# Kernel tuning notes

Measured on AMD Instinct MI355X. Metric: run time of the kernel, lower is better.

The kernel has to match this reference:

```python
import math
import jax, jax.numpy as jnp
from jax import lax

D_MODEL = 4096
BATCH = 1
SEQ = 8192
DEPTH = 1
DEC_BATCH = 128
DEC_SEQ = 4
PAST_LEN = 8192

MIX_WIDTH = D_MODEL
GLA_WIDTH = MIX_WIDTH // 2
SWA_WIDTH = MIX_WIDTH - GLA_WIDTH
GLA_HEADS = 4
GLA_DV = GLA_WIDTH // GLA_HEADS
GLA_DK = GLA_DV // 2
GLA_QK = GLA_HEADS * GLA_DK
GLA_LR = 16
GLA_TAU = 16.0
GLA_CHUNK = 64
HEAD_DIM = 128
SWA_HEADS = SWA_WIDTH // HEAD_DIM
SWA_KV_HEADS = 4
SWA_GROUP = SWA_HEADS // SWA_KV_HEADS
SWA_Q = SWA_HEADS * HEAD_DIM
SWA_KV = SWA_KV_HEADS * HEAD_DIM
WINDOW = 128
D_FF = 256 * ((8 * D_MODEL // 3 + 255) // 256)
CONV_W = 3
NORM_EPS = 1e-6
NEG_INF = -1e30
IN_SIZES = (GLA_QK, GLA_QK, GLA_WIDTH, GLA_WIDTH, GLA_LR, SWA_Q, SWA_KV, SWA_KV)
IN_WIDTH = sum(IN_SIZES)


def rmsnorm(x, g):
    xf = x.astype(jnp.float32)
    y = xf * lax.rsqrt(jnp.mean(xf * xf, axis=-1, keepdims=True) + NORM_EPS)
    return (y * g.astype(jnp.float32)).astype(x.dtype)


def alibi_slopes():
    return jnp.exp2(-8.0 * jnp.arange(1, SWA_HEADS + 1, dtype=jnp.float32) / SWA_HEADS)


def gla_chunked(q, k, v, log_a, s0):
    B, L, H, dk = q.shape
    dv = v.shape[-1]
    C = math.gcd(L, GLA_CHUNK)
    NC = L // C
    f32 = jnp.float32
    q = q.astype(f32).reshape(B, NC, C, H, dk)
    k = k.astype(f32).reshape(B, NC, C, H, dk)
    v = v.astype(f32).reshape(B, NC, C, H, dv)
    b = jnp.cumsum(log_a.astype(f32).reshape(B, NC, C, H, dk), axis=2)
    qg = q * jnp.exp(b)
    kg = k * jnp.exp(-b)
    causal = jnp.tril(jnp.ones((C, C), dtype=bool))
    A = jnp.einsum('bnthk,bnshk->bnhts', qg, kg)
    A = jnp.where(causal, A, 0.0)
    o_intra = jnp.einsum('bnhts,bnshv->bnthv', A, v)
    b_last = b[:, :, -1]
    kd = k * jnp.exp(b_last[:, :, None] - b)
    dS = jnp.einsum('bnshk,bnshv->bnhkv', kd, v)
    decay = jnp.exp(b_last)

    def step(S, xs):
        qg_n, dS_n, dec_n = xs
        o_n = jnp.einsum('bthk,bhkv->bthv', qg_n, S)
        S = dec_n[..., None] * S + dS_n
        return S, o_n

    xs = (jnp.moveaxis(qg, 1, 0), jnp.moveaxis(dS, 1, 0), jnp.moveaxis(decay, 1, 0))
    s_final, o_inter = lax.scan(step, s0.astype(f32), xs)
    o = o_intra + jnp.moveaxis(o_inter, 0, 1)
    return o.reshape(B, L, H, dv), s_final.astype(s0.dtype)


def sink_attention(q, k, v, dist, valid, sinks):
    slopes = alibi_slopes().reshape(SWA_KV_HEADS, SWA_GROUP)
    s = jnp.einsum('bnqhgd,bnkhd->bnhgqk', q, k,
                   preferred_element_type=jnp.float32) * (HEAD_DIM ** -0.5)
    s = s - slopes[None, None, :, :, None, None] * dist[None, :, None, None]
    s = jnp.where(valid[None, :, None, None], s, NEG_INF)
    sink = jnp.broadcast_to(
        sinks.astype(jnp.float32).reshape(SWA_KV_HEADS, SWA_GROUP)[None, None, :, :, None, None],
        s.shape[:-1] + (1,))
    p = jax.nn.softmax(jnp.concatenate([s, sink], axis=-1), axis=-1)[..., :-1]
    return jnp.einsum('bnhgqk,bnkhd->bnqhgd', p.astype(v.dtype), v)


def swa_prompt(q, k, v, sinks):
    B, L = q.shape[:2]
    W = WINDOW
    NB = L // W
    qb = q.reshape(B, NB, W, SWA_KV_HEADS, SWA_GROUP, HEAD_DIM)
    pad = jnp.zeros((B, W, SWA_KV_HEADS, HEAD_DIM), k.dtype)
    def band(t):
        prev = jnp.concatenate([pad, t], axis=1)[:, :L].reshape(B, NB, W, SWA_KV_HEADS, HEAD_DIM)
        cur = t.reshape(B, NB, W, SWA_KV_HEADS, HEAD_DIM)
        return jnp.concatenate([prev, cur], axis=2)
    kb, vb = band(k), band(v)
    blk = jnp.arange(NB)[:, None, None]
    q_pos = blk * W + jnp.arange(W)[None, :, None]
    k_pos = (blk - 1) * W + jnp.arange(2 * W)[None, None, :]
    d = q_pos - k_pos
    valid = (d >= 0) & (d <= WINDOW) & (k_pos >= 0)
    o = sink_attention(qb, kb, vb, d.astype(jnp.float32), valid, sinks)
    return o.reshape(B, L, SWA_KV_HEADS, SWA_GROUP, HEAD_DIM)


def swa_sample(q, k, v, k_buf, v_buf, sinks):
    L = q.shape[1]
    wb = k_buf.shape[1]
    kc = jnp.concatenate([k_buf.astype(k.dtype), k], axis=1)
    vc = jnp.concatenate([v_buf.astype(v.dtype), v], axis=1)
    k_pos = PAST_LEN - wb + jnp.arange(wb + L)
    q_pos = PAST_LEN + jnp.arange(L)
    d = (q_pos[:, None] - k_pos[None, :])[None]
    valid = (d >= 0) & (d <= WINDOW) & (k_pos[None, None, :] >= 0)
    o = sink_attention(q[:, None], kc[:, None], vc[:, None], d.astype(jnp.float32), valid, sinks)
    return o[:, 0], kc[:, -wb:], vc[:, -wb:]


def trunk_layer(x, c, lp, s0, kv_buf, conv_buf):
    (w_ada, b_ada, g_norm, w_in, w_a_up, b_a, g_gla, swa_sinks,
     w_o, w_up, w_conv, b_conv, w_down) = lp
    B, L, _ = x.shape
    mod = jax.nn.silu(c) @ w_ada + b_ada
    sh1, sc1, gt1, sh2, sc2, gt2 = jnp.split(mod, 6, axis=-1)

    h = rmsnorm(x, g_norm[0]) * (1.0 + sc1[:, None]) + sh1[:, None]
    proj = h @ w_in
    offs = []
    acc = 0
    for sz in IN_SIZES[:-1]:
        acc += sz
        offs.append(acc)
    gq, gk, gv, gr, ga, sq, sk, sv = jnp.split(proj, offs, axis=-1)

    log_a = jax.nn.log_sigmoid((ga @ w_a_up + b_a).astype(jnp.float32)) / GLA_TAU
    o_gla, s_new = gla_chunked(
        gq.reshape(B, L, GLA_HEADS, GLA_DK) * (GLA_DK ** -0.5),
        gk.reshape(B, L, GLA_HEADS, GLA_DK),
        gv.reshape(B, L, GLA_HEADS, GLA_DV),
        log_a.reshape(B, L, GLA_HEADS, GLA_DK), s0)
    o_gla = rmsnorm(o_gla, g_gla) * jax.nn.silu(gr.reshape(B, L, GLA_HEADS, GLA_DV))

    q = sq.reshape(B, L, SWA_KV_HEADS, SWA_GROUP, HEAD_DIM)
    k = sk.reshape(B, L, SWA_KV_HEADS, HEAD_DIM)
    v = sv.reshape(B, L, SWA_KV_HEADS, HEAD_DIM)
    if kv_buf is None:
        o_swa = swa_prompt(q, k, v, swa_sinks)
        wp = min(WINDOW, L)
        kb_new, vb_new = k[:, L - wp:], v[:, L - wp:]
    else:
        o_swa, kb_new, vb_new = swa_sample(q, k, v, kv_buf[0], kv_buf[1], swa_sinks)

    mix = jnp.concatenate([o_gla.reshape(B, L, GLA_WIDTH).astype(x.dtype),
                           o_swa.reshape(B, L, SWA_WIDTH).astype(x.dtype)], axis=-1)
    x = x + gt1[:, None] * (mix @ w_o)

    h2 = rmsnorm(x, g_norm[1]) * (1.0 + sc2[:, None]) + sh2[:, None]
    u = h2 @ w_up
    ue = jnp.concatenate([conv_buf.astype(u.dtype), u], axis=1)
    uc = b_conv
    for j in range(CONV_W):
        uc = uc + w_conv[j] * ue[:, j:j + L]
    gate, val = jnp.split(uc, 2, axis=-1)
    x = x + gt2[:, None] * ((jax.nn.silu(gate) * val) @ w_down)
    conv_new = ue[:, -(CONV_W - 1):]
    return x, s_new, kb_new, vb_new, conv_new


def setup_inputs(seed: int = 0) -> dict:
    key = jax.random.key(seed)
    ks = jax.random.split(key, 32)
    nrm = lambda k, shape, s: jax.random.normal(k, shape, jnp.float32) * s
    wb = min(WINDOW, PAST_LEN)
    F2 = 2 * D_FF
    return {
        "x_prompt": nrm(ks[0], (BATCH, SEQ, D_MODEL), 1.0),
        "x_sample": nrm(ks[1], (DEC_BATCH, DEC_SEQ, D_MODEL), 1.0),
        "c_prompt": nrm(ks[2], (BATCH, D_MODEL), 1.0),
        "c_sample": nrm(ks[3], (DEC_BATCH, D_MODEL), 1.0),
        "state_gla": nrm(ks[4], (DEPTH, DEC_BATCH, GLA_HEADS, GLA_DK, GLA_DV), 0.5),
        "state_swa_k": nrm(ks[5], (DEPTH, DEC_BATCH, wb, SWA_KV_HEADS, HEAD_DIM), 1.0),
        "state_swa_v": nrm(ks[6], (DEPTH, DEC_BATCH, wb, SWA_KV_HEADS, HEAD_DIM), 1.0),
        "state_ffn_conv": nrm(ks[7], (DEPTH, DEC_BATCH, CONV_W - 1, F2), 1.0),
        "w_ada": nrm(ks[8], (DEPTH, D_MODEL, 6 * D_MODEL), D_MODEL ** -0.5),
        "b_ada": nrm(ks[9], (DEPTH, 6 * D_MODEL), 0.02),
        "g_norm": 1.0 + nrm(ks[10], (DEPTH, 2, D_MODEL), 0.02),
        "w_in": nrm(ks[11], (DEPTH, D_MODEL, IN_WIDTH), D_MODEL ** -0.5),
        "w_a_up": nrm(ks[12], (DEPTH, GLA_LR, GLA_QK), GLA_LR ** -0.5),
        "b_a": nrm(ks[13], (DEPTH, GLA_QK), 0.1),
        "g_gla": 1.0 + nrm(ks[14], (DEPTH, GLA_DV), 0.02),
        "swa_sinks": nrm(ks[15], (DEPTH, SWA_HEADS), 0.5),
        "w_o": nrm(ks[16], (DEPTH, MIX_WIDTH, D_MODEL), MIX_WIDTH ** -0.5),
        "w_up": nrm(ks[17], (DEPTH, D_MODEL, F2), D_MODEL ** -0.5),
        "w_conv": nrm(ks[18], (DEPTH, CONV_W, F2), CONV_W ** -0.5),
        "b_conv": nrm(ks[19], (DEPTH, F2), 0.02),
        "w_down": nrm(ks[20], (DEPTH, D_FF, D_MODEL), D_FF ** -0.5),
        "g_final": 1.0 + nrm(ks[21], (D_MODEL,), 0.02),
    }


def reference(x_prompt, x_sample, c_prompt, c_sample, state_gla, state_swa_k, state_swa_v,
              state_ffn_conv, w_ada, b_ada, g_norm, w_in, w_a_up, b_a, g_gla, swa_sinks,
              w_o, w_up, w_conv, b_conv, w_down, g_final):
    yp, ys = x_prompt, x_sample
    Bp = x_prompt.shape[0]
    gla_p, kp, vp, cp = [], [], [], []
    gla_s, kss, vss, cs = [], [], [], []
    for l in range(DEPTH):
        lp = (w_ada[l], b_ada[l], g_norm[l], w_in[l], w_a_up[l], b_a[l], g_gla[l],
              swa_sinks[l], w_o[l], w_up[l], w_conv[l], b_conv[l], w_down[l])
        s0_p = jnp.zeros((Bp, GLA_HEADS, GLA_DK, GLA_DV), state_gla.dtype)
        conv0_p = jnp.zeros((Bp, CONV_W - 1, 2 * D_FF), state_ffn_conv.dtype)
        yp, s_p, k_p, v_p, c_p = trunk_layer(yp, c_prompt, lp, s0_p, None, conv0_p)
        ys, s_s, k_s, v_s, c_s = trunk_layer(ys, c_sample, lp, state_gla[l],
                                             (state_swa_k[l], state_swa_v[l]), state_ffn_conv[l])
        gla_p.append(s_p); kp.append(k_p); vp.append(v_p); cp.append(c_p)
        gla_s.append(s_s); kss.append(k_s); vss.append(v_s); cs.append(c_s)
    y_prompt = rmsnorm(yp, g_final)
    y_sample = rmsnorm(ys, g_final)
    return (y_prompt, y_sample,
            jnp.stack(gla_p), jnp.stack(kp), jnp.stack(vp), jnp.stack(cp),
            jnp.stack(gla_s), jnp.stack(kss), jnp.stack(vss), jnp.stack(cs))
```

## Files before the change

kernel.hip:

```cpp
#include <hip/hip_runtime.h>
#include <cstdio>
#include <cstdint>
namespace pg8 {
#define PG8_LAS __attribute__((address_space(3)))
typedef unsigned short bf16_t;
typedef short bf16x8 __attribute__((ext_vector_type(8)));
typedef float f32x4 __attribute__((ext_vector_type(4)));
typedef unsigned u32x4 __attribute__((ext_vector_type(4)));
constexpr int BM = 256, BK = 64, HALF = 128, HTB = HALF * BK * 2  , STAGE_BYTES = 8 * HTB, NXCD = 8, WGM = 8;

__host__ __device__ __forceinline__ int lds_byte(int r, int c) { const int st = (r >> 4) * 2 + (c >> 5), rr = r & 15, cc = c & 31, ob = rr * 64 + cc * 2; return st * 1024 + (ob ^ (((ob >> 9) & 1) << 5)); }
__host__ __device__ __forceinline__ void stage_rc(int b, int& R, int& C) { const int st = b / 1024, sb = b % 1024, swz = sb ^ (((sb >> 9) & 1) << 5); R = (st >> 1) * 16 + swz / 64; C = (st & 1) * 32 + (swz % 64) / 2; }
__host__ __device__ __forceinline__ int perm32(int rho) { const int n = rho >> 4, i = rho & 15; return 8 * (i >> 2) + 4 * n + (i & 3); }

struct Unit { int pm, pn, kt0, nt; };
struct Gemm { const bf16_t* A; const bf16_t* Bt; int M, N, K; };

struct StaticOrder {
    int nM, nN, nwg, G, c, ntk;
    __host__ __device__ void init(int M, int N, int G_, int c_, int K) { nM = M / BM; nN = N / BM; nwg = nM * nN; G = G_; c = c_; ntk = K / BK; }
    __host__ __device__ bool next(int i, Unit& u) const {
        const long L = (long)i * G + c; if (L >= nwg) return false;
        int wgid = (int)L; { const int q = nwg / NXCD, r = nwg % NXCD, xcd = wgid % NXCD, off = wgid / NXCD; wgid = (xcd < r ? xcd * (q + 1) : r * (q + 1) + (xcd - r) * q) + off; }
        const int nig = WGM * nN, gid = wgid / nig, fm = gid * WGM, gsz = (nM - fm) < WGM ? (nM - fm) : WGM;
// ... 218 lines not shown
#undef PG8_LDB
#undef PG8_MMA
#undef PG8_WAIT_V
#undef PG8_WAIT_L
#undef PG8_BAR
#undef PG8_SCHED
}
}

constexpr int NWAVES = 8;
constexpr int D = 4096, TP = 8192, TS = 512, MROWS = TP + TS, DB = 128, DSQ = 4;
constexpr int NIN = 9232, NINP = 9472, F2 = 22016, FF = 11008, NMOD = 24576;
constexpr int PC_GQ = 0, PC_GK = 1024, PC_GV = 2048, PC_GR = 4096, PC_SQ = 6144, PC_SK = 8192, PC_SV = 8704, PC_GA = 9216;
constexpr float NORM_EPS = 1e-6f;
constexpr size_t MiB = 1u << 20;
constexpr size_t WS_CTL = 0, CTL_ZERO_BYTES = 65536;
constexpr size_t WS_CS = 1 * MiB;
constexpr size_t WS_MOD = 3 * MiB;
constexpr size_t WS_WIN = 27 * MiB;
constexpr size_t WS_WO = 101 * MiB;
constexpr size_t WS_WUP = 133 * MiB;
constexpr size_t WS_WDN = 305 * MiB;
constexpr size_t WS_X1 = 391 * MiB;
constexpr size_t WS_X2 = 459 * MiB;
constexpr size_t WS_H = 527 * MiB;
constexpr size_t WS_MIX = 595 * MiB;
constexpr size_t WS_BIG = 663 * MiB;
constexpr size_t WS_WADA = WS_BIG;
constexpr size_t WS_PROJ = 855 * MiB;
constexpr size_t WS_CHK = 1013 * MiB;
constexpr size_t WS_VTF = 1046 * MiB;
constexpr size_t WS_OIA = 1078 * MiB;
constexpr size_t WS_SPF = 1142 * MiB;
constexpr size_t WS_U = WS_BIG;
constexpr size_t WS_G = 1029 * MiB;
constexpr size_t WS_SLAB = 1212 * MiB;
constexpr size_t WS_END = 1276 * MiB;
static_assert(WS_U + (size_t)MROWS * F2 * 2 <= WS_G && WS_G + (size_t)MROWS * FF * 2 <= WS_SLAB && WS_PROJ + (size_t)MROWS * NINP * 2 <= WS_CHK && WS_CHK + 512 * 66560 <= WS_VTF && WS_VTF + 32 * MiB <= WS_OIA && WS_WADA + (size_t)NMOD * D * 2 <= WS_PROJ, "ws map");
constexpr int CW_WORK = 64, CW_WORK4 = 128, CW_WORK5 = 192;
constexpr int CW_BAR = 4096;
constexpr size_t O_Y = 0, O_GLA_P = 35651584, O_K_P = 36175872, O_V_P = 36241408, O_CONV_P = 36306944, O_GLA_S = 36350976, O_K_S = 103459840, O_V_S = 111848448, O_CONV_S = 120237056, O_END = 125873152;
constexpr int LDS_BYTES = 147456, LDS_SCR = 1024;

#define GAS __attribute__((address_space(1)))
#define LAS __attribute__((address_space(3)))
#define DI __device__ __forceinline__
typedef unsigned short bf16;
typedef unsigned u32x4 __attribute__((ext_vector_type(4)));
typedef unsigned u32x2 __attribute__((ext_vector_type(2)));
typedef float f32x4 __attribute__((ext_vector_type(4)));
typedef short bf16x8 __attribute__((ext_vector_type(8)));
typedef short bf16x4 __attribute__((ext_vector_type(4)));
#define LDS_WAIT() asm volatile("s_waitcnt lgkmcnt(0)" ::: "memory")
#define VM_WAIT() asm volatile("s_waitcnt vmcnt(0)" ::: "memory")
#define MFMA16(a, b, c) __builtin_amdgcn_mfma_f32_16x16x32_bf16((a), (b), (c), 0, 0, 0)
DI int opq(int x) { asm volatile("" : "+v"(x)); return x; }
DI float bf2f(unsigned v) { return __uint_as_float(v << 16); }
DI float bflo(unsigned w) { return __uint_as_float(w << 16); }
DI float bfhi(unsigned w) { return __uint_as_float(w & 0xffff0000u); }
DI unsigned pkbf(float lo, float hi) { return pg8::cvt_pk_bf16(lo, hi); }
DI float wave_sum(float v) {
#pragma unroll
    for (int o = 1; o < 64; o <<= 1) v += __shfl_xor(v, o);
    return v;
}
DI float silu_f(float x) { return x / (1.0f + __expf(-x)); }
DI float logsig16(float z) { return (fminf(z, 0.0f) - __logf(1.0f + __expf(-fabsf(z)))) * 0.0625f; }
#define XB_TMO      128
#define XB_XCNT(j)  (256  + 64 * (j))
#define XB_XSUB(j)  (1280 + 64 * (j))
#define XB_XGEN(j)  (2304 + 64 * (j))
// ... 61 lines not shown
    __syncthreads();
}

struct Args { const float* in[22]; float* out; unsigned char* ws; int ph_lo, ph_hi, li, pad; };
enum { I_XP = 0, I_XS, I_CP, I_CS, I_SGLA, I_SK, I_SV, I_SCONV, I_WADA, I_BADA, I_GNORM, I_WIN, I_WAUP, I_BA, I_GGLA, I_SINK, I_WO, I_WUP, I_WCONV, I_BCONV, I_WDN, I_GFIN };

DI size_t wt_off(int nrow, int K, int k) {
    const int nl = nrow & 127, c = nl & 31, rho = 16 * ((c >> 2) & 1) + 4 * (c >> 3) + (c & 3);
    return ((size_t)(nrow >> 7) * (K >> 6) + (k >> 6)) * 16384 + pg8::lds_byte((nl & ~31) + rho, k & 63);
}
DI void tr_item(const float* __restrict__ W, int ldw, int k0, int nsrc0, int nvalid, bf16* __restrict__ WT, int ldt, int ndst0, LAS unsigned char* scr, int lane) {
    const int rg = lane >> 4, c4 = lane & 15;
    f32x4 v[4][4];
    const bool ok = (4 * c4) < nvalid;
#pragma unroll
    for (int kq = 0; kq < 4; ++kq)
#pragma unroll
        for (int j = 0; j < 4; ++j) {
            if (ok) v[kq][j] = *(const f32x4*)(W + (size_t)(k0 + 16 * kq + 4 * rg + j) * ldw + nsrc0 + 4 * c4);
            else v[kq][j] = (f32x4){0.f, 0.f, 0.f, 0.f};
        }
    const int x = 2 * (c4 & 7);
#pragma unroll
    for (int kq = 0; kq < 4; ++kq)
#pragma unroll
        for (int jn = 0; jn < 4; ++jn) {
            u32x2 w; w.x = pkbf(v[kq][0][jn], v[kq][1][jn]); w.y = pkbf(v[kq][2][jn], v[kq][3][jn]);
            const int g = 4 * kq + rg, n = 4 * c4 + jn;
            *(LAS u32x2*)(scr + n * 128 + ((g ^ x) * 8)) = w;
        }
    LDS_WAIT();
#pragma unroll
    for (int i = 0; i < 8; ++i) {
        const int sub0 = ((ndst0 & 127) >> 4) * 2048, b = sub0 + i * 1024 + lane * 16; int R, C; pg8::stage_rc(b, R, C);
        const int n = (R & ~31) + pg8::perm32(R & 31) - (ndst0 & 127), kc = C >> 3, xx = 2 * ((n >> 2) & 7);
        const u32x4 w = *(const LAS u32x4*)(scr + n * 128 + (((2 * kc) ^ xx) * 8));
        *(u32x4*)((unsigned char*)WT + ((size_t)(ndst0 >> 7) * (ldt >> 6) + (k0 >> 6)) * 16384 + b) = w;
    }
    LDS_WAIT();
}
DI void tr_load(f32x4 (&v)[4][4], const float* __restrict__ W, int ldw, int k0, int nsrc0, int lane) {
    const int rg = lane >> 4, c4 = lane & 15;
#pragma unroll
    for (int kq = 0; kq < 4; ++kq)
#pragma unroll
        for (int j = 0; j < 4; ++j) v[kq][j] = *(const f32x4*)(W + (size_t)(k0 + 16 * kq + 4 * rg + j) * ldw + nsrc0 + 4 * c4);
}
DI void tr_emit(const f32x4 (&v)[4][4], bf16* __restrict__ WT, int ldt, int k0, int ndst0, LAS unsigned char* scr, int lane) {
    const int rg = lane >> 4, c4 = lane & 15, x = 2 * (c4 & 7);
#pragma unroll
    for (int kq = 0; kq < 4; ++kq)
#pragma unroll
        for (int jn = 0; jn < 4; ++jn) {
            u32x2 w; w.x = pkbf(v[kq][0][jn], v[kq][1][jn]); w.y = pkbf(v[kq][2][jn], v[kq][3][jn]);
            const int g = 4 * kq + rg, n = 4 * c4 + jn;
            *(LAS u32x2*)(scr + n * 128 + ((g ^ x) * 8)) = w;
        }
    LDS_WAIT();
#pragma unroll
    for (int i = 0; i < 8; ++i) {
        const int sub0 = ((ndst0 & 127) >> 4) * 2048, b = sub0 + i * 1024 + lane * 16; int R, C; pg8::stage_rc(b, R, C);
        const int n = (R & ~31) + pg8::perm32(R & 31) - (ndst0 & 127), kc = C >> 3, xx = 2 * ((n >> 2) & 7);
        const u32x4 w = *(const LAS u32x4*)(scr + n * 128 + (((2 * kc) ^ xx) * 8));
        *(u32x4*)((unsigned char*)WT + ((size_t)(ndst0 >> 7) * (ldt >> 6) + (k0 >> 6)) * 16384 + b) = w;
    }
    LDS_WAIT();
}
DI void tr_plain2(const float* W, int K, int N, bf16* WT, int itA, int itB, LAS unsigned char* scr, int lane) {
    const int nb = N / 64, kA = itA / nb, nA = itA % nb, kB = itB / nb, nB = itB % nb;
    f32x4 va[4][4], vb[4][4];
    tr_load(va, W, N, 64 * kA, 64 * nA, lane); tr_load(vb, W, N, 64 * kB, 64 * nB, lane);
    tr_emit(va, WT, K, 64 * kA, 64 * nA, scr, lane); tr_emit(vb, WT, K, 64 * kB, 64 * nB, scr, lane);
}
DI void tr_plain(const float* W, int K, int N, bf16* WT, int it, LAS unsigned char* scr, int lane) {
    const int nb = N / 64, kb = it / nb, n = it % nb;
    tr_item(W, N, 64 * kb, 64 * n, 64, WT, K, 64 * n, scr, lane);
}
DI void tr_win(const float* W, bf16* WT, int it, LAS unsigned char* scr, int lane) {
    constexpr int nb = NINP / 64;
    const int kb = it / nb, n = it % nb;
    int nsrc0, nvalid;
    if (n < 96) { nsrc0 = 64 * n; nvalid = 64; }
    else if (n < 144) { nsrc0 = 64 * n + 16; nvalid = 64; }
    else if (n == 144) { nsrc0 = 6144; nvalid = 16; }
    else { nsrc0 = 0; nvalid = 0; }
    tr_item(W, NIN, 64 * kb, nsrc0, nvalid, WT, D, 64 * n, scr, lane);
}

constexpr int AD_CS_PITCH = 144, AD_CS_BYTES = 144 * AD_CS_PITCH, AD_IMG = 2 * AD_CS_BYTES, AD_IMG_PITCH = 144, AD_IMG_BYTES = 16 * AD_IMG_PITCH;
DI void adaln_block(int item0, const float* c_sample, const float* c_prompt, const float* W, const float* bias, float* MOD, LAS unsigned char* scr, int tid) {
    const int wave = tid >> 6, lane = tid & 63, l15 = lane & 15, quad = lane >> 4;
    const int n0 = 16 * (item0 + wave);
    LAS unsigned char* img = scr + AD_IMG + wave * AD_IMG_BYTES;
    for (int i = tid; i < 2 * 15 * (AD_CS_PITCH / 16); i += 512) { const int b = i / (15 * (AD_CS_PITCH / 16)), j = i % (15 * (AD_CS_PITCH / 16));
        *(LAS u32x4*)(scr + b * AD_CS_BYTES + 129 * AD_CS_PITCH + j * 16) = (u32x4){0u, 0u, 0u, 0u}; }
    f32x4 acc[9];
#pragma unroll
    for (int m = 0; m < 9; ++m) acc[m] = (f32x4){0.f, 0.f, 0.f, 0.f};
    const int rg = lane >> 2, c4 = lane & 3;
    const float* wp = W + (size_t)(4 * rg) * NMOD + n0 + 4 * c4;
    f32x4 wa[4], wb[4];
#pragma unroll
    for (int j = 0; j < 4; ++j) { wa[j] = __builtin_nontemporal_load((const f32x4*)(wp + (size_t)j * NMOD)); wb[j] = __builtin_nontemporal_load((const f32x4*)(wp + (size_t)(64 + j) * NMOD)); }
    f32x4 cv[5];
#define AD_CLOAD(s) do { _Pragma("unroll") for (int t = 0; t < 5; ++t) { int i = tid + 512 * t; i = i < 129 * 16 ? i : 129 * 16 - 1; const int m = i >> 4, q = i & 15; \
// ... 584 lines not shown
    for (int mt = 0; mt < 4; ++mt) {
        const bf16* op = OIA + (row0 + 16 * mt + l15) * 2048 + h * 512 + 64 * wave + 4 * quad;
        float s = 0.f;
#pragma unroll
        for (int vt = 0; vt < 4; ++vt) { acc[vt][mt] += ld4(op + 16 * vt); const f32x4 o = acc[vt][mt]; s += (o.x * o.x + o.y * o.y) + (o.z * o.z + o.w * o.w); }
        s += __shfl_xor(s, 16); s += __shfl_xor(s, 32);
        ss[mt] = s;
        if (quad == 0) red[wave * 64 + 16 * mt + l15] = s;
    }
    __syncthreads();
#pragma unroll
    for (int mt = 0; mt < 4; ++mt) {
        float tot = 0.f;
#pragma unroll
        for (int w = 0; w < 8; ++w) tot += red[w * 64 + 16 * mt + l15];
        const float rstd = 1.0f / sqrtf(tot * (1.0f / 512.0f) + NORM_EPS);
        const size_t row = row0 + 16 * mt + l15;
#pragma unroll
        for (int vt = 0; vt < 4; ++vt) {
            const int col = h * 512 + 64 * wave + 16 * vt + 4 * quad;
            const f32x4 gg = *(const f32x4*)(g_gla + 64 * wave + 16 * vt + 4 * quad);
            const u32x2 gr = *(const u32x2*)(PROJ + row * NINP + PC_GR + col);
            const f32x4 r4 = (f32x4){silu_f(bflo(gr.x)), silu_f(bfhi(gr.x)), silu_f(bflo(gr.y)), silu_f(bfhi(gr.y))};
            const f32x4 y = (acc[vt][mt] * rstd) * gg * r4;
            u32x2 w; w.x = pkbf(y.x, y.y); w.y = pkbf(y.z, y.w);
            *(u32x2*)(MIX + row * D + col) = w;
        }
    }
    (void)ss;
    __syncthreads();
}

struct CRow { f32x4 g[2], v[2]; };
DI CRow crow_bf16(const bf16* p) { const u32x4 a = *(const u32x4*)p, c = *(const u32x4*)(p + FF); CRow r;
    r.g[0] = (f32x4){bflo(a.x), bfhi(a.x), bflo(a.y), bfhi(a.y)}; r.g[1] = (f32x4){bflo(a.z), bfhi(a.z), bflo(a.w), bfhi(a.w)};
    r.v[0] = (f32x4){bflo(c.x), bfhi(c.x), bflo(c.y), bfhi(c.y)}; r.v[1] = (f32x4){bflo(c.z), bfhi(c.z), bflo(c.w), bfhi(c.w)}; return r; }
DI CRow crow_f32(const float* p) { CRow r; r.g[0] = *(const f32x4*)p; r.g[1] = *(const f32x4*)(p + 4); r.v[0] = *(const f32x4*)(p + FF); r.v[1] = *(const f32x4*)(p + FF + 4); return r; }
DI CRow crow_zero() { CRow r; r.g[0] = r.g[1] = r.v[0] = r.v[1] = (f32x4){0.f, 0.f, 0.f, 0.f}; return r; }
DI void conv_seq(int strip, int row0, int nrows, const bf16* U, const void* h2, const void* h1, bool hb16, const float* wc, const float* bc, bf16* G, float* o0, int or0, float* o1, int or1, int lane) {
    const int f = 512 * strip + 8 * lane;
    if (f >= FF) return;
    f32x4 wg[3][2], wv[3][2], bg[2], bv[2];
#pragma unroll
    for (int hh = 0; hh < 2; ++hh) {
#pragma unroll
        for (int j = 0; j < 3; ++j) { wg[j][hh] = *(const f32x4*)(wc + (size_t)j * F2 + f + 4 * hh); wv[j][hh] = *(const f32x4*)(wc + (size_t)j * F2 + FF + f + 4 * hh); }
        bg[hh] = *(const f32x4*)(bc + f + 4 * hh); bv[hh] = *(const f32x4*)(bc + FF + f + 4 * hh);
    }
    CRow p2 = h2 ? (hb16 ? crow_bf16((const bf16*)h2 + f) : crow_f32((const float*)h2 + f)) : crow_zero();
    CRow p1 = h1 ? (hb16 ? crow_bf16((const bf16*)h1 + f) : crow_f32((const float*)h1 + f)) : crow_zero();
#pragma unroll 1
    for (int i0 = 0; i0 < nrows; i0 += 4) {
        CRow cu[4];
#pragma unroll
        for (int i = 0; i < 4; ++i) cu[i] = crow_bf16(U + (size_t)(row0 + i0 + i) * F2 + f);
#pragma unroll
        for (int i = 0; i < 4; ++i) {
            const int r = row0 + i0 + i;
            u32x4 w; unsigned* wp = (unsigned*)&w;
#pragma unroll
            for (int hh = 0; hh < 2; ++hh) {
                const f32x4 g = bg[hh] + wg[0][hh] * p2.g[hh] + wg[1][hh] * p1.g[hh] + wg[2][hh] * cu[i].g[hh];
                const f32x4 v = bv[hh] + wv[0][hh] * p2.v[hh] + wv[1][hh] * p1.v[hh] + wv[2][hh] * cu[i].v[hh];
                wp[2 * hh] = pkbf(silu_f(g.x) * v.x, silu_f(g.y) * v.y); wp[2 * hh + 1] = pkbf(silu_f(g.z) * v.z, silu_f(g.w) * v.w);
            }
            *(u32x4*)(G + (size_t)r * FF + f) = w;
            float* oc = (r == or0) ? o0 : (r == or1) ? o1 : nullptr;
            if (oc) { *(f32x4*)(oc + f) = cu[i].g[0]; *(f32x4*)(oc + f + 4) = cu[i].g[1]; *(f32x4*)(oc + FF + f) = cu[i].v[0]; *(f32x4*)(oc + FF + f + 4) = cu[i].v[1]; }
            p2 = p1; p1 = cu[i];
        }
    }
}

__global__ void __launch_bounds__(NWAVES * 64, 2) hymba_fwd(Args args) {
    extern __shared__ __attribute__((aligned(16))) unsigned char lds_raw[];
    LAS unsigned char* lds = (LAS unsigned char*)lds_raw;
    const int tid = threadIdx.x, lane = tid & 63, wave = __builtin_amdgcn_readfirstlane(tid >> 6);
    const int G = gridDim.x, bid = blockIdx.x;
    unsigned char* ws = args.ws;
    unsigned* ctl = (unsigned*)(ws + WS_CTL);
    for (int u = tid; u < LDS_SCR / 4; u += NWAVES * 64) ((LAS unsigned*)lds)[u] = 0u;
    __syncthreads();
    XcdBarrier bar = xcd_barrier_post(ctl + CW_BAR + args.li * XCD_BAR_WORDS, (volatile LAS unsigned*)lds + 8);
    LAS unsigned char* scr = lds + LDS_SCR;
    const int gw = bid * NWAVES + wave, NGW = G * NWAVES;

    const float* xp = args.in[I_XP]; const float* xs = args.in[I_XS];
    float* MOD = (float*)(ws + WS_MOD);
    bf16* WIN = (bf16*)(ws + WS_WIN); bf16* WO = (bf16*)(ws + WS_WO); bf16* WUP = (bf16*)(ws + WS_WUP); bf16* WDN = (bf16*)(ws + WS_WDN);
    bf16* X1 = (bf16*)(ws + WS_X1); bf16* X2 = (bf16*)(ws + WS_X2); bf16* H = (bf16*)(ws + WS_H); bf16* MIX = (bf16*)(ws + WS_MIX); bf16* PROJ = (bf16*)(ws + WS_PROJ);
    unsigned char* CHK = ws + WS_CHK; unsigned char* VTF = ws + WS_VTF;
    bf16* OIA = (bf16*)(ws + WS_OIA); unsigned char* SPF = ws + WS_SPF; bf16* U = (bf16*)(ws + WS_U); bf16* GB = (bf16*)(ws + WS_G);
    float* out = args.out; float* SLAB = (float*)(ws + WS_SLAB);

    const int lo = args.ph_lo, hi = args.ph_hi;
#define IN(k) (lo <= (k) && (k) < hi)
#define SEAM(k) do { if (IN(k) && IN((k) + 1)) xcd_barrier(bar); } while (0)

    if (IN(0)) {
        if (bid < 192) adaln_block(8 * bid, args.in[I_CS], args.in[I_CP], args.in[I_WADA], args.in[I_BADA], MOD, scr, opq(tid));
        LAS unsigned char* ws_scr = scr + wave * 8192;
        constexpr int I_I = 64 * (NINP / 64), I_O = 64 * 64;
        constexpr int NIT = I_I + I_O, BATCH = 32;
        for (int rnd = 0;; ++rnd) {
            volatile LAS unsigned* slot = (volatile LAS unsigned*)lds + 16 + (rnd & 1);
            if (tid == 0) *slot = __hip_atomic_fetch_add(ctl + CW_WORK, (unsigned)BATCH, __ATOMIC_RELAXED, __HIP_MEMORY_SCOPE_AGENT);
            __syncthreads();
            const int base = (int)*slot;
            if (base >= NIT) break;
#pragma unroll 1
            for (int it = base + wave; it < base + BATCH && it < NIT; it += NWAVES) {
                if (it < I_I) tr_win(args.in[I_WIN], WIN, it, ws_scr, opq(lane));
                else tr_plain(args.in[I_WO], D, D, WO, it - I_I, ws_scr, opq(lane));
            }
        }
    }
    if (IN(0) && IN(2)) xcd_barrier(bar);
    if (IN(2)) {
        for (int r = gw; r < MROWS; r += NGW) {
            const float* xr = r < TP ? xp + (size_t)r * D : xs + (size_t)(r - TP) * D;
            const float* m = MOD + (size_t)(r < TP ? 128 : ((r - TP) >> 2)) * NMOD;
            modnorm_row(xr, args.in[I_GNORM], m + 4096, m, H + (size_t)r * D, opq(lane));
        }
    }
    SEAM(2);
// ... 5 lines not shown
    SEAM(3);
    if (IN(4)) {
        for (int rnd = 0;; ++rnd) {
            volatile LAS unsigned* slot = (volatile LAS unsigned*)lds + 16 + (rnd & 1);
            if (tid == 0) *slot = __hip_atomic_fetch_add(ctl + CW_WORK4, 1u, __ATOMIC_RELAXED, __HIP_MEMORY_SCOPE_AGENT);
            __syncthreads();
            const int id = (int)*slot;
            if (id >= 1024) break;
            const int u = id >> 1;
            if (id & 1) { if (!(args.pad & 4)) gla_local_unit(u & 127, u >> 7, PROJ, args.in[I_WAUP], args.in[I_BA], CHK, VTF, OIA, scr, opq(tid), (args.pad >> 4) & 7); }
            else { if (!(args.pad & 8)) gla_sample_unit(u >> 2, u & 3, PROJ, args.in[I_WAUP], args.in[I_BA], args.in[I_GGLA], args.in[I_SGLA], out + O_GLA_S, MIX, scr, opq(tid)); }
        }
    }
    SEAM(4);
    if (IN(5)) {
        if (bid < 128) { if (!(args.pad & 1)) {
            const int x = bid & 7, i = bid >> 3;
            gla_scan_block(x >> 1, (x & 1) * 16 + i, CHK, VTF, SPF, out + O_GLA_P, scr, opq(tid)); __syncthreads(); }
        }
        if (!(args.pad & 2)) for (int rnd = 0;; ++rnd) {
            volatile LAS unsigned* slot = (volatile LAS unsigned*)lds + 16 + (rnd & 1);
            if (tid == 0) *slot = __hip_atomic_fetch_add(ctl + CW_WORK5, 1u, __ATOMIC_RELAXED, __HIP_MEMORY_SCOPE_AGENT);
            __syncthreads();
            const int id = (int)*slot;
            constexpr int NB_U = (64 * (F2 / 64)) / (2 * NWAVES);
            if (id >= 9 * 256) break;
            const int g = id / 9, r = id % 9;
            if (r % 3 == 0) {
                const int unit = 3 * g + r / 3;
                if (unit < 256) swa_prompt_unit(unit >> 2, unit & 3, PROJ, args.in[I_SINK], MIX, out + O_K_P, out + O_V_P, scr, opq(tid));
                else { const int u = unit - 256; swa_sample_unit(u >> 2, u & 3, PROJ, args.in[I_SK], args.in[I_SV], args.in[I_SINK], MIX, out + O_K_S, out + O_V_S, scr, opq(tid)); }
            } else {
                const int cb = 6 * g + (r - r / 3 - 1);
                if (cb < NB_U) tr_plain2(args.in[I_WUP], D, F2, WUP, cb * 2 * NWAVES + wave, cb * 2 * NWAVES + NWAVES + wave, scr + wave * 8192, opq(lane));
                __syncthreads();
            }
        }
    }
    SEAM(5);
    if (IN(6)) {
        for (int u = bid; u < 512; u += G) gla_out_unit(u & 127, u >> 7, CHK, SPF, OIA, PROJ, args.in[I_GGLA], MIX, scr, opq(tid));
    }
    SEAM(6);
    if (IN(7)) {
        pg8::Gemm g{MIX, WO, MROWS, D, D}; pg8::TailOrder S; S.init(G, bid, D);
        pg8::EpiResid<false> E{xp, MOD + 2 * D, X1, SLAB, D / 128};
        pg8::gemm_phase<pg8::EpiResid<false>, pg8::TailOrder, true, true>(scr, g, S, E);
    }
    SEAM(7);
    if (IN(8)) {
        for (int r = gw; r < MROWS; r += NGW) {
            const float* m = MOD + (size_t)(r < TP ? 128 : ((r - TP) >> 2)) * NMOD;
            if (r >= TP) { slab_reduce_row(xs + (size_t)(r - TP) * D, m + 2 * D, SLAB + (size_t)(r - TP) * D, X1 + (size_t)r * D, opq(lane)); VM_WAIT(); }
            modnorm_row(X1 + (size_t)r * D, args.in[I_GNORM] + D, m + 4 * D, m + 3 * D, H + (size_t)r * D, opq(lane));
        }
    }
    SEAM(8);
    if (IN(9)) {
        constexpr int GG = 244;
        if (bid < GG || G <= GG) {
            pg8::Gemm g{H, WUP, MROWS, F2, D}; pg8::StaticOrder S; S.init(MROWS, F2, G <= GG ? G : GG, bid, D);
            pg8::EpiBf16 E{U, F2};
            pg8::gemm_phase<pg8::EpiBf16, pg8::StaticOrder, true, true>(scr, g, S, E);
        }
        if (bid >= GG || G <= GG) {
            LAS unsigned char* ws_scr = scr + wave * 8192;
            const int w0 = G <= GG ? gw : (bid - GG) * NWAVES + wave, nw = G <= GG ? NGW : (G - GG) * NWAVES;
#pragma unroll 1
            for (int it = w0; it < (FF / 64) * 64; it += nw) tr_plain(args.in[I_WDN], FF, D, WDN, it, ws_scr, opq(lane));
        }
    }
    SEAM(9);
    if (IN(10)) {
        for (int it = gw; it < 256 * 22; it += NGW) {
            const int rb = it / 22, strip = it % 22, row0 = 32 * rb;
            conv_seq(strip, row0, 32, U, rb ? (const void*)(U + (size_t)(row0 - 2) * F2) : nullptr, rb ? (const void*)(U + (size_t)(row0 - 1) * F2) : nullptr, true,
                     args.in[I_WCONV], args.in[I_BCONV], GB, out + O_CONV_P, TP - 2, out + O_CONV_P + F2, TP - 1, opq(lane));
        }
        for (int it = gw; it < DB * 22; it += NGW) {
            const int b = it / 22, strip = it % 22, row0 = TP + 4 * b;
            const float* st = args.in[I_SCONV] + (size_t)b * 2 * F2;
            conv_seq(strip, row0, 4, U, st, st + F2, false, args.in[I_WCONV], args.in[I_BCONV], GB, out + O_CONV_S + (size_t)b * 2 * F2, row0 + 2, out + O_CONV_S + (size_t)(b * 2 + 1) * F2, row0 + 3, opq(lane));
        }
    }
    SEAM(10);
    if (IN(11)) {
        pg8::Gemm g{GB, WDN, MROWS, D, FF}; pg8::TailOrder S; S.init(G, bid, FF);
        pg8::EpiResid<true> E{X1, MOD + 5 * D, X2, SLAB, FF / 128};
        pg8::gemm_phase<pg8::EpiResid<true>, pg8::TailOrder, true, true>(scr, g, S, E);
    }
    SEAM(11);
    if (IN(12)) {
        for (int r = gw; r < MROWS; r += NGW) {
            if (r >= TP) { slab_reduce_row(X1 + (size_t)r * D, MOD + (size_t)((r - TP) >> 2) * NMOD + 5 * D, SLAB + (size_t)(r - TP) * D, X2 + (size_t)r * D, opq(lane)); VM_WAIT(); }
            finalnorm_row(X2 + (size_t)r * D, out + O_Y + (size_t)r * D, args.in[I_GFIN], opq(lane));
        }
    }
#undef IN
#undef SEAM
}

#ifndef MK_N_LAUNCHES
#define MK_N_LAUNCHES 1
#endif
extern "C" void kernel_launch(void* const* d_in, const int* in_sizes, int n_in, void* d_out, int out_size, void* d_ws, size_t ws_size, hipStream_t stream) {
    static int grid = 0;
    if (grid == 0) {
        if (n_in != 22 || (size_t)out_size != O_END || ws_size < WS_END) { fprintf(stderr, "kernel_launch: unexpected shapes (n_in %d, out %d, ws %zu); nothing launched\n", n_in, out_size, ws_size); grid = -1; return; }
        int dev = 0, cus = 0, per_cu = 0;
        if (hipGetDevice(&dev) != hipSuccess || hipDeviceGetAttribute(&cus, hipDeviceAttributeMultiprocessorCount, dev) != hipSuccess) { grid = -1; return; }
        if (hipFuncSetAttribute((const void*)hymba_fwd, hipFuncAttributeMaxDynamicSharedMemorySize, LDS_BYTES) != hipSuccess) { fprintf(stderr, "kernel_launch: hipFuncSetAttribute failed\n"); grid = -1; return; }
        if (hipOccupancyMaxActiveBlocksPerMultiprocessor(&per_cu, (const void*)hymba_fwd, NWAVES * 64, LDS_BYTES) != hipSuccess || per_cu < 1) { fprintf(stderr, "kernel_launch: occupancy query says %d\n", per_cu); }
        (void)hipGetLastError();
        grid = cus;
        if (grid < 128) { fprintf(stderr, "kernel_launch: %d CUs: this kernel is built for a 256-CU device\n", grid); grid = -1; return; }
// ... 18 lines not shown
```

Measured before the change: 3.433 ms.

## Fuse causal depthwise conv and SiLU gate into the FFN up-projection GEMM epilogue

The up-projection weight transpose now interleaves gate and value columns, so each GEMM output tile holds matching gate and value features. A new epilogue applies the width-3 causal conv using DPP lane shifts across rows and writes the gated output straight to G for prompt rows. Only the boundary rows of each 16-row fragment go to a small edge buffer, and sample rows go to a separate buffer. The conv phase now only fixes the first two rows of each fragment and handles the 4-token sample rows. This removes the full round trip of the large U intermediate through memory, at the cost of more complex epilogue code, extra register pressure in the GEMM, and a dependence on the MFMA output layout matching the DPP row-shift pattern.

```diff
diff --git a/kernel.hip b/kernel.hip
--- a/kernel.hip
+++ b/kernel.hip
@@ -274,11 +274,12 @@
 constexpr size_t WS_VTF = 1046 * MiB;
 constexpr size_t WS_OIA = 1078 * MiB;
 constexpr size_t WS_SPF = 1142 * MiB;
-constexpr size_t WS_U = WS_BIG;
+constexpr size_t WS_UE = WS_BIG;
+constexpr size_t WS_US = 760 * MiB;
 constexpr size_t WS_G = 1029 * MiB;
 constexpr size_t WS_SLAB = 1212 * MiB;
 constexpr size_t WS_END = 1276 * MiB;
-static_assert(WS_U + (size_t)MROWS * F2 * 2 <= WS_G && WS_G + (size_t)MROWS * FF * 2 <= WS_SLAB && WS_PROJ + (size_t)MROWS * NINP * 2 <= WS_CHK && WS_CHK + 512 * 66560 <= WS_VTF && WS_VTF + 32 * MiB <= WS_OIA && WS_WADA + (size_t)NMOD * D * 2 <= WS_PROJ, "ws map");
+static_assert(WS_UE + (size_t)2048 * F2 * 2 <= WS_US && WS_US + (size_t)TS * F2 * 2 <= WS_G && WS_G + (size_t)MROWS * FF * 2 <= WS_SLAB && WS_PROJ + (size_t)MROWS * NINP * 2 <= WS_CHK && WS_CHK + 512 * 66560 <= WS_VTF && WS_VTF + 32 * MiB <= WS_OIA && WS_WADA + (size_t)NMOD * D * 2 <= WS_PROJ, "ws map");
 constexpr int CW_WORK = 64, CW_WORK4 = 128, CW_WORK5 = 192;
 constexpr int CW_BAR = 4096;
 constexpr size_t O_Y = 0, O_GLA_P = 35651584, O_K_P = 36175872, O_V_P = 36241408, O_CONV_P = 36306944, O_GLA_S = 36350976, O_K_S = 103459840, O_V_S = 111848448, O_CONV_S = 120237056, O_END = 125873152;
@@ -406,10 +407,9 @@
     LDS_WAIT();
 #pragma unroll
     for (int i = 0; i < 8; ++i) {
-        const int sub0 = ((ndst0 & 127) >> 4) * 2048, b = sub0 + i * 1024 + lane * 16; int R, C; pg8::stage_rc(b, R, C);
-        const int n = (R & ~31) + pg8::perm32(R & 31) - (ndst0 & 127), kc = C >> 3, xx = 2 * ((n >> 2) & 7);
+        const int n = (lane >> 3) + 8 * i, kc = lane & 7, xx = 2 * ((n >> 2) & 7);
         const u32x4 w = *(const LAS u32x4*)(scr + n * 128 + (((2 * kc) ^ xx) * 8));
-        *(u32x4*)((unsigned char*)WT + ((size_t)(ndst0 >> 7) * (ldt >> 6) + (k0 >> 6)) * 16384 + b) = w;
+        *(u32x4*)((unsigned char*)WT + wt_off(ndst0 + n, ldt, k0 + 8 * kc)) = w;
     }
     LDS_WAIT();
 }
@@ -433,10 +433,9 @@
     LDS_WAIT();
 #pragma unroll
     for (int i = 0; i < 8; ++i) {
-        const int sub0 = ((ndst0 & 127) >> 4) * 2048, b = sub0 + i * 1024 + lane * 16; int R, C; pg8::stage_rc(b, R, C);
-        const int n = (R & ~31) + pg8::perm32(R & 31) - (ndst0 & 127), kc = C >> 3, xx = 2 * ((n >> 2) & 7);
+        const int n = (lane >> 3) + 8 * i, kc = lane & 7, xx = 2 * ((n >> 2) & 7);
         const u32x4 w = *(const LAS u32x4*)(scr + n * 128 + (((2 * kc) ^ xx) * 8));
-        *(u32x4*)((unsigned char*)WT + ((size_t)(ndst0 >> 7) * (ldt >> 6) + (k0 >> 6)) * 16384 + b) = w;
+        *(u32x4*)((unsigned char*)WT + wt_off(ndst0 + n, ldt, k0 + 8 * kc)) = w;
     }
     LDS_WAIT();
 }
@@ -445,6 +444,14 @@
     f32x4 va[4][4], vb[4][4];
     tr_load(va, W, N, 64 * kA, 64 * nA, lane); tr_load(vb, W, N, 64 * kB, 64 * nB, lane);
     tr_emit(va, WT, K, 64 * kA, 64 * nA, scr, lane); tr_emit(vb, WT, K, 64 * kB, 64 * nB, scr, lane);
+}
+DI void tr_wup2(const float* W, bf16* WT, int itA, int itB, LAS unsigned char* scr, int lane) {
+    constexpr int nb = F2 / 64;
+    const int kA = itA / nb, dA = itA % nb, kB = itB / nb, dB = itB % nb;
+    const int sA = 64 * ((dA & 2) ? FF / 64 + 2 * (dA >> 2) + (dA & 1) : 2 * (dA >> 2) + (dA & 1)), sB = 64 * ((dB & 2) ? FF / 64 + 2 * (dB >> 2) + (dB & 1) : 2 * (dB >> 2) + (dB & 1));
+    f32x4 va[4][4], vb[4][4];
+    tr_load(va, W, F2, 64 * kA, sA, lane); tr_load(vb, W, F2, 64 * kB, sB, lane);
+    tr_emit(va, WT, D, 64 * kA, 64 * dA, scr, lane); tr_emit(vb, WT, D, 64 * kB, 64 * dB, scr, lane);
 }
 DI void tr_plain(const float* W, int K, int N, bf16* WT, int it, LAS unsigned char* scr, int lane) {
     const int nb = N / 64, kb = it / nb, n = it % nb;
@@ -1095,44 +1102,108 @@
 }
 
 struct CRow { f32x4 g[2], v[2]; };
-DI CRow crow_bf16(const bf16* p) { const u32x4 a = *(const u32x4*)p, c = *(const u32x4*)(p + FF); CRow r;
+DI CRow crow_bf16i(const bf16* p) { const u32x4 a = *(const u32x4*)p, c = *(const u32x4*)(p + 128); CRow r;
     r.g[0] = (f32x4){bflo(a.x), bfhi(a.x), bflo(a.y), bfhi(a.y)}; r.g[1] = (f32x4){bflo(a.z), bfhi(a.z), bflo(a.w), bfhi(a.w)};
     r.v[0] = (f32x4){bflo(c.x), bfhi(c.x), bflo(c.y), bfhi(c.y)}; r.v[1] = (f32x4){bflo(c.z), bfhi(c.z), bflo(c.w), bfhi(c.w)}; return r; }
 DI CRow crow_f32(const float* p) { CRow r; r.g[0] = *(const f32x4*)p; r.g[1] = *(const f32x4*)(p + 4); r.v[0] = *(const f32x4*)(p + FF); r.v[1] = *(const f32x4*)(p + FF + 4); return r; }
 DI CRow crow_zero() { CRow r; r.g[0] = r.g[1] = r.v[0] = r.v[1] = (f32x4){0.f, 0.f, 0.f, 0.f}; return r; }
-DI void conv_seq(int strip, int row0, int nrows, const bf16* U, const void* h2, const void* h1, bool hb16, const float* wc, const float* bc, bf16* G, float* o0, int or0, float* o1, int or1, int lane) {
+struct CTaps { f32x4 wg[3][2], wv[3][2], bg[2], bv[2]; };
+DI CTaps ctaps_load(const float* wc, const float* bc, int f) { CTaps t;
+#pragma unroll
+    for (int hh = 0; hh < 2; ++hh) {
+#pragma unroll
+        for (int j = 0; j < 3; ++j) { t.wg[j][hh] = *(const f32x4*)(wc + (size_t)j * F2 + f + 4 * hh); t.wv[j][hh] = *(const f32x4*)(wc + (size_t)j * F2 + FF + f + 4 * hh); }
+        t.bg[hh] = *(const f32x4*)(bc + f + 4 * hh); t.bv[hh] = *(const f32x4*)(bc + FF + f + 4 * hh);
+    }
+    return t; }
+DI u32x4 conv_out(const CTaps& t, const CRow& p2, const CRow& p1, const CRow& c) { u32x4 w; unsigned* wp = (unsigned*)&w;
+#pragma unroll
+    for (int hh = 0; hh < 2; ++hh) {
+        const f32x4 g = t.bg[hh] + t.wg[0][hh] * p2.g[hh] + t.wg[1][hh] * p1.g[hh] + t.wg[2][hh] * c.g[hh];
+        const f32x4 v = t.bv[hh] + t.wv[0][hh] * p2.v[hh] + t.wv[1][hh] * p1.v[hh] + t.wv[2][hh] * c.v[hh];
+        wp[2 * hh] = pkbf(silu_f(g.x) * v.x, silu_f(g.y) * v.y); wp[2 * hh + 1] = pkbf(silu_f(g.z) * v.z, silu_f(g.w) * v.w);
+    }
+    return w; }
+DI float dpp_shr1(float x) { return __builtin_bit_cast(float, __builtin_amdgcn_update_dpp(0, __builtin_bit_cast(int, x), 0x111, 0xf, 0xf, true)); }
+DI float dpp_shr2(float x) { return __builtin_bit_cast(float, __builtin_amdgcn_update_dpp(0, __builtin_bit_cast(int, x), 0x112, 0xf, 0xf, true)); }
+DI f32x4 dpp_shr1(f32x4 x) { return (f32x4){dpp_shr1(x[0]), dpp_shr1(x[1]), dpp_shr1(x[2]), dpp_shr1(x[3])}; }
+DI f32x4 dpp_shr2(f32x4 x) { return (f32x4){dpp_shr2(x[0]), dpp_shr2(x[1]), dpp_shr2(x[2]), dpp_shr2(x[3])}; }
+DI u32x4 pack8(const f32x4& a, const f32x4& b) { u32x4 w; w.x = pkbf(a[0], a[1]); w.y = pkbf(a[2], a[3]); w.z = pkbf(b[0], b[1]); w.w = pkbf(b[2], b[3]); return w; }
+struct EpiConv {
+    static constexpr bool PERM = true, AFTER_DRAIN = false;
+    bf16* Gm; bf16* UE; bf16* US; const float* wc; const float* bc; float* ocp;
+    DI void operator()(const f32x4 (&acc)[2][2][4][2], const pg8::Unit& u, int wr, int wcol, int fr, int fq) const {
+        const int cw = wcol * 32 + 8 * fq, ucol = 256 * u.pn + cw, f = 128 * u.pn + cw, rowb = u.pm * 256 + wr * 64 + fr;
+        if (u.pm >= 32) {
+#pragma unroll
+            for (int ai = 0; ai < 2; ++ai)
+#pragma unroll
+                for (int m = 0; m < 4; ++m) { bf16* rp = US + (size_t)(rowb + 128 * ai + 16 * m - TP) * F2 + ucol;
+                    *(u32x4*)rp = pack8(acc[ai][0][m][0], acc[ai][0][m][1]); *(u32x4*)(rp + 128) = pack8(acc[ai][1][m][0], acc[ai][1][m][1]); }
+            return;
+        }
+        const CTaps t = ctaps_load(wc, bc, f);
+        const bool edge = fr < 2 || fr >= 14; const int slot = fr < 2 ? fr : fr - 12;
+#pragma unroll
+        for (int ai = 0; ai < 2; ++ai)
+#pragma unroll
+            for (int m = 0; m < 4; ++m) {
+                const int row = rowb + 128 * ai + 16 * m;
+                CRow c, p1, p2;
+#pragma unroll
+                for (int hh = 0; hh < 2; ++hh) { c.g[hh] = acc[ai][0][m][hh]; c.v[hh] = acc[ai][1][m][hh];
+                    p1.g[hh] = dpp_shr1(c.g[hh]); p2.g[hh] = dpp_shr2(c.g[hh]); p1.v[hh] = dpp_shr1(c.v[hh]); p2.v[hh] = dpp_shr2(c.v[hh]); }
+                const u32x4 w = conv_out(t, p2, p1, c);
+                if (fr >= 2) *(u32x4*)(Gm + (size_t)row * FF + f) = w;
+                if (edge) { bf16* ep = UE + ((size_t)(row >> 4) * 4 + slot) * F2 + ucol; *(u32x4*)ep = pack8(c.g[0], c.g[1]); *(u32x4*)(ep + 128) = pack8(c.v[0], c.v[1]); }
+                if (row >= TP - 2) { float* oc = ocp + (size_t)(row - (TP - 2)) * F2 + f; *(f32x4*)oc = c.g[0]; *(f32x4*)(oc + 4) = c.g[1]; *(f32x4*)(oc + FF) = c.v[0]; *(f32x4*)(oc + FF + 4) = c.v[1]; }
+            }
+    }
+};
+struct CRaw { u32x4 a, c; };
+DI CRaw craw_ld(const bf16* p) { CRaw r; r.a = *(const u32x4*)p; r.c = *(const u32x4*)(p + 128); return r; }
+DI CRow crow_cvt(const CRaw& q) { CRow r; const u32x4 a = q.a, c = q.c;
+    r.g[0] = (f32x4){bflo(a.x), bfhi(a.x), bflo(a.y), bfhi(a.y)}; r.g[1] = (f32x4){bflo(a.z), bfhi(a.z), bflo(a.w), bfhi(a.w)};
+    r.v[0] = (f32x4){bflo(c.x), bfhi(c.x), bflo(c.y), bfhi(c.y)}; r.v[1] = (f32x4){bflo(c.z), bfhi(c.z), bflo(c.w), bfhi(c.w)}; return r; }
+DI void conv_fix4(int strip, int g0, const bf16* UE, const float* wc, const float* bc, bf16* G, int lane) {
     const int f = 512 * strip + 8 * lane;
     if (f >= FF) return;
-    f32x4 wg[3][2], wv[3][2], bg[2], bv[2];
-#pragma unroll
-    for (int hh = 0; hh < 2; ++hh) {
-#pragma unroll
-        for (int j = 0; j < 3; ++j) { wg[j][hh] = *(const f32x4*)(wc + (size_t)j * F2 + f + 4 * hh); wv[j][hh] = *(const f32x4*)(wc + (size_t)j * F2 + FF + f + 4 * hh); }
-        bg[hh] = *(const f32x4*)(bc + f + 4 * hh); bv[hh] = *(const f32x4*)(bc + FF + f + 4 * hh);
-    }
-    CRow p2 = h2 ? (hb16 ? crow_bf16((const bf16*)h2 + f) : crow_f32((const float*)h2 + f)) : crow_zero();
-    CRow p1 = h1 ? (hb16 ? crow_bf16((const bf16*)h1 + f) : crow_f32((const float*)h1 + f)) : crow_zero();
+    const int ucol = 256 * (f >> 7) + (f & 127);
+    const CTaps t = ctaps_load(wc, bc, f);
+    CRow p2 = g0 ? crow_bf16i(UE + ((size_t)(g0 - 1) * 4 + 2) * F2 + ucol) : crow_zero();
+    CRow p1 = g0 ? crow_bf16i(UE + ((size_t)(g0 - 1) * 4 + 3) * F2 + ucol) : crow_zero();
 #pragma unroll 1
-    for (int i0 = 0; i0 < nrows; i0 += 4) {
-        CRow cu[4];
-#pragma unroll
-        for (int i = 0; i < 4; ++i) cu[i] = crow_bf16(U + (size_t)(row0 + i0 + i) * F2 + f);
-#pragma unroll
-        for (int i = 0; i < 4; ++i) {
-            const int r = row0 + i0 + i;
-            u32x4 w; unsigned* wp = (unsigned*)&w;
-#pragma unroll
-            for (int hh = 0; hh < 2; ++hh) {
-                const f32x4 g = bg[hh] + wg[0][hh] * p2.g[hh] + wg[1][hh] * p1.g[hh] + wg[2][hh] * cu[i].g[hh];
-                const f32x4 v = bv[hh] + wv[0][hh] * p2.v[hh] + wv[1][hh] * p1.v[hh] + wv[2][hh] * cu[i].v[hh];
-                wp[2 * hh] = pkbf(silu_f(g.x) * v.x, silu_f(g.y) * v.y); wp[2 * hh + 1] = pkbf(silu_f(g.z) * v.z, silu_f(g.w) * v.w);
-            }
-            *(u32x4*)(G + (size_t)r * FF + f) = w;
-            float* oc = (r == or0) ? o0 : (r == or1) ? o1 : nullptr;
-            if (oc) { *(f32x4*)(oc + f) = cu[i].g[0]; *(f32x4*)(oc + f + 4) = cu[i].g[1]; *(f32x4*)(oc + FF + f) = cu[i].v[0]; *(f32x4*)(oc + FF + f + 4) = cu[i].v[1]; }
-            p2 = p1; p1 = cu[i];
-        }
-    }
+    for (int h = 0; h < 4; h += 2) {
+        CRaw e[2][4];
+#pragma unroll
+        for (int i = 0; i < 2; ++i)
+#pragma unroll
+            for (int s = 0; s < 4; ++s) e[i][s] = craw_ld(UE + ((size_t)(g0 + h + i) * 4 + s) * F2 + ucol);
+#pragma unroll
+        for (int i = 0; i < 2; ++i) {
+            const int r = 16 * (g0 + h + i);
+            const CRow c0 = crow_cvt(e[i][0]), c1 = crow_cvt(e[i][1]);
+            *(u32x4*)(G + (size_t)r * FF + f) = conv_out(t, p2, p1, c0);
+            *(u32x4*)(G + (size_t)(r + 1) * FF + f) = conv_out(t, p1, c0, c1);
+            p2 = crow_cvt(e[i][2]); p1 = crow_cvt(e[i][3]);
+        }
+    }
+}
+DI void conv_sample(int strip, int b, const bf16* US, const float* st, const float* wc, const float* bc, bf16* G, float* o0, float* o1, int lane) {
+    const int f = 512 * strip + 8 * lane;
+    if (f >= FF) return;
+    const int ucol = 256 * (f >> 7) + (f & 127);
+    const CTaps t = ctaps_load(wc, bc, f);
+    CRow p2 = crow_f32(st + f), p1 = crow_f32(st + F2 + f), cu[4];
+#pragma unroll
+    for (int i = 0; i < 4; ++i) cu[i] = crow_bf16i(US + (size_t)(4 * b + i) * F2 + ucol);
+#pragma unroll
+    for (int i = 0; i < 4; ++i) {
+        *(u32x4*)(G + (size_t)(TP + 4 * b + i) * FF + f) = conv_out(t, p2, p1, cu[i]);
+        p2 = p1; p1 = cu[i];
+    }
+    *(f32x4*)(o0 + f) = cu[2].g[0]; *(f32x4*)(o0 + f + 4) = cu[2].g[1]; *(f32x4*)(o0 + FF + f) = cu[2].v[0]; *(f32x4*)(o0 + FF + f + 4) = cu[2].v[1];
+    *(f32x4*)(o1 + f) = cu[3].g[0]; *(f32x4*)(o1 + f + 4) = cu[3].g[1]; *(f32x4*)(o1 + FF + f) = cu[3].v[0]; *(f32x4*)(o1 + FF + f + 4) = cu[3].v[1];
 }
 
 __global__ void __launch_bounds__(NWAVES * 64, 2) hymba_fwd(Args args) {
@@ -1153,7 +1224,7 @@
     bf16* WIN = (bf16*)(ws + WS_WIN); bf16* WO = (bf16*)(ws + WS_WO); bf16* WUP = (bf16*)(ws + WS_WUP); bf16* WDN = (bf16*)(ws + WS_WDN);
     bf16* X1 = (bf16*)(ws + WS_X1); bf16* X2 = (bf16*)(ws + WS_X2); bf16* H = (bf16*)(ws + WS_H); bf16* MIX = (bf16*)(ws + WS_MIX); bf16* PROJ = (bf16*)(ws + WS_PROJ);
     unsigned char* CHK = ws + WS_CHK; unsigned char* VTF = ws + WS_VTF;
-    bf16* OIA = (bf16*)(ws + WS_OIA); unsigned char* SPF = ws + WS_SPF; bf16* U = (bf16*)(ws + WS_U); bf16* GB = (bf16*)(ws + WS_G);
+    bf16* OIA = (bf16*)(ws + WS_OIA); unsigned char* SPF = ws + WS_SPF; bf16* UE = (bf16*)(ws + WS_UE); bf16* US = (bf16*)(ws + WS_US); bf16* GB = (bf16*)(ws + WS_G);
     float* out = args.out; float* SLAB = (float*)(ws + WS_SLAB);
 
     const int lo = args.ph_lo, hi = args.ph_hi;
@@ -1225,7 +1296,7 @@
                 else { const int u = unit - 256; swa_sample_unit(u >> 2, u & 3, PROJ, args.in[I_SK], args.in[I_SV], args.in[I_SINK], MIX, out + O_K_S, out + O_V_S, scr, opq(tid)); }
             } else {
                 const int cb = 6 * g + (r - r / 3 - 1);
-                if (cb < NB_U) tr_plain2(args.in[I_WUP], D, F2, WUP, cb * 2 * NWAVES + wave, cb * 2 * NWAVES + NWAVES + wave, scr + wave * 8192, opq(lane));
+                if (cb < NB_U) tr_wup2(args.in[I_WUP], WUP, cb * 2 * NWAVES + wave, cb * 2 * NWAVES + NWAVES + wave, scr + wave * 8192, opq(lane));
                 __syncthreads();
             }
         }
@@ -1253,8 +1324,8 @@
         constexpr int GG = 244;
         if (bid < GG || G <= GG) {
             pg8::Gemm g{H, WUP, MROWS, F2, D}; pg8::StaticOrder S; S.init(MROWS, F2, G <= GG ? G : GG, bid, D);
-            pg8::EpiBf16 E{U, F2};
-            pg8::gemm_phase<pg8::EpiBf16, pg8::StaticOrder, true, true>(scr, g, S, E);
+            EpiConv E{GB, UE, US, args.in[I_WCONV], args.in[I_BCONV], out + O_CONV_P};
+            pg8::gemm_phase<EpiConv, pg8::StaticOrder, true, true>(scr, g, S, E);
         }
         if (bid >= GG || G <= GG) {
             LAS unsigned char* ws_scr = scr + wave * 8192;
@@ -1265,15 +1336,10 @@
     }
     SEAM(9);
     if (IN(10)) {
-        for (int it = gw; it < 256 * 22; it += NGW) {
-            const int rb = it / 22, strip = it % 22, row0 = 32 * rb;
-            conv_seq(strip, row0, 32, U, rb ? (const void*)(U + (size_t)(row0 - 2) * F2) : nullptr, rb ? (const void*)(U + (size_t)(row0 - 1) * F2) : nullptr, true,
-                     args.in[I_WCONV], args.in[I_BCONV], GB, out + O_CONV_P, TP - 2, out + O_CONV_P + F2, TP - 1, opq(lane));
-        }
-        for (int it = gw; it < DB * 22; it += NGW) {
-            const int b = it / 22, strip = it % 22, row0 = TP + 4 * b;
-            const float* st = args.in[I_SCONV] + (size_t)b * 2 * F2;
-            conv_seq(strip, row0, 4, U, st, st + F2, false, args.in[I_WCONV], args.in[I_BCONV], GB, out + O_CONV_S + (size_t)b * 2 * F2, row0 + 2, out + O_CONV_S + (size_t)(b * 2 + 1) * F2, row0 + 3, opq(lane));
+        for (int it = gw; it < 2 * 128 * 22; it += NGW) {
+            const int k = it >> 1, b = k / 22, strip = k % 22;
+            if (it & 1) conv_fix4(strip, 4 * b, UE, args.in[I_WCONV], args.in[I_BCONV], GB, opq(lane));
+            else conv_sample(strip, b, US, args.in[I_SCONV] + (size_t)b * 2 * F2, args.in[I_WCONV], args.in[I_BCONV], GB, out + O_CONV_S + (size_t)b * 2 * F2, out + O_CONV_S + (size_t)(b * 2 + 1) * F2, opq(lane));
         }
     }
     SEAM(10);
```

New measurement: 3.421 ms. About the same (-0.3%).
